# Kernel tuning notes

Measured on AMD Instinct MI355X. Metric: run time of the kernel, lower is better.

## Reference

```python
"""Hybrid bidirectional encoder layer: parallel RG-LRU + multi-head latent attention branches
merged by per-channel sigmoid gates, a memory cross-attention sub-layer, and a SwiGLU FFN.

Inputs:
  x         (BATCH, SEQ, D_MODEL) float32   residual stream
  mem       (BATCH, 256, D_MODEL) float32   fixed memory tokens
  positions (BATCH, SEQ) int32             absolute positions (used by the rotary key/query part of MLA)
  + all learned parameters (stacked with a leading DEPTH axis)
Output:
  (BATCH, SEQ, D_MODEL) float32
"""
import jax, jax.numpy as jnp
from jax import lax
import numpy as np

D_MODEL = 4096
BATCH = 2
SEQ = 8192
DEPTH = 1

MEM_LEN = 256
MEM_HEADS = 4
MEM_HEAD_DIM = 256
LRU_WIDTH = D_MODEL
LRU_HEADS = 16
LRU_BLOCK_W = LRU_WIDTH // LRU_HEADS
CONV_WIDTH = 4
LRU_C = 8.0
MLA_HEADS = 32
QK_NOPE = 128
QK_ROPE = 64
V_HEAD = 128
Q_LORA = 1024
KV_LORA = 512
ROPE_THETA = 10000.0
Q_BLOCK = 128
D_FF = -(-8 * D_MODEL // (3 * 256)) * 256
EPS = 1e-6

IN_SPLITS = (LRU_WIDTH, LRU_WIDTH, Q_LORA, KV_LORA, QK_ROPE, D_MODEL, D_MODEL)
IN_COLS = sum(IN_SPLITS)


def _rmsnorm(t, g):
    t32 = t.astype(jnp.float32)
    inv = lax.rsqrt(jnp.mean(t32 * t32, axis=-1, keepdims=True) + EPS)
    return (t32 * inv * g.astype(jnp.float32)).astype(t.dtype)


def _split_cols(t, sizes):
    idx = np.cumsum(sizes)[:-1].tolist()
    return jnp.split(t, idx, axis=-1)


def _rope_tables(positions):
    inv_freq = ROPE_THETA ** (-jnp.arange(0, QK_ROPE, 2, dtype=jnp.float32) / QK_ROPE)
    ang = positions.astype(jnp.float32)[..., None] * inv_freq
    return jnp.cos(ang)[:, :, None, :], jnp.sin(ang)[:, :, None, :]


def _apply_rope(t, cos, sin):
    t32 = t.astype(jnp.float32)
    t1, t2 = jnp.split(t32, 2, axis=-1)
    return jnp.concatenate([t1 * cos - t2 * sin, t2 * cos + t1 * sin], axis=-1).astype(t.dtype)


def _depthwise_conv_centred(t, w, b):
    left = CONV_WIDTH // 2
    right = CONV_WIDTH - 1 - left
    s = t.shape[1]
    tp = jnp.pad(t, ((0, 0), (left, right), (0, 0)))
    out = b.astype(t.dtype)
    for k in range(CONV_WIDTH):
        out = out + tp[:, k:k + s] * w[k]
    return out


def _scan_combine(c1, c2):
    a1, b1 = c1
    a2, b2 = c2
    return a1 * a2, a2 * b1 + b2


def _rg_lru(xc, wa, ba, wx, bx, lam, reverse):
    bsz, s, w = xc.shape
    xb = xc.reshape(bsz, s, LRU_HEADS, LRU_BLOCK_W)
    r = jax.nn.sigmoid(jnp.einsum('bsnd,nde->bsne', xb, wa) + ba).reshape(bsz, s, w)
    i = jax.nn.sigmoid(jnp.einsum('bsnd,nde->bsne', xb, wx) + bx).reshape(bsz, s, w)
    log_a = LRU_C * r.astype(jnp.float32) * jax.nn.log_sigmoid(lam.astype(jnp.float32))
    a = jnp.exp(log_a)
    mult = jnp.sqrt(-jnp.expm1(2.0 * log_a))
    pos = jnp.arange(s)
    first = (pos == (s - 1)) if reverse else (pos == 0)
    mult = jnp.where(first[None, :, None], 1.0, mult)
    bterm = mult * (i * xc).astype(jnp.float32)
    _, h = lax.associative_scan(_scan_combine, (a, bterm), reverse=reverse, axis=1)
    return h.astype(xc.dtype)


def _mla_attention(q, k, v):
    bsz, s, h, dqk = q.shape
    nblk = s // Q_BLOCK
    q = q * jnp.asarray((QK_NOPE + QK_ROPE) ** -0.5, q.dtype)
    qb = q.reshape(bsz, nblk, Q_BLOCK, h, dqk).transpose(1, 0, 2, 3, 4)

    def one_block(q_blk):
        sc = jnp.einsum('bqhd,bkhd->bhqk', q_blk, k, preferred_element_type=jnp.float32)
        p = jax.nn.softmax(sc, axis=-1)
        return jnp.einsum('bhqk,bkhd->bqhd', p.astype(v.dtype), v)

    o = lax.map(one_block, qb)
    return o.transpose(1, 0, 2, 3, 4).reshape(bsz, s, h * V_HEAD)


def setup_inputs(seed: int = 0) -> dict:
    key = jax.random.key(seed)
    ks = iter(jax.random.split(key, 48))
    L = DEPTH

    def nrm(shape, scale):
        return jax.random.normal(next(ks), shape, jnp.float32) * scale

    def gain(shape):
        return 1.0 + 0.01 * jax.random.normal(next(ks), shape, jnp.float32)

    def lru_lambda():
        a8 = jax.random.uniform(next(ks), (L, LRU_WIDTH), jnp.float32, 0.9, 0.999)
        a = a8 ** (1.0 / LRU_C)
        return jnp.log(a) - jnp.log1p(-a)

    x = jax.random.normal(next(ks), (BATCH, SEQ, D_MODEL), jnp.float32)
    mem = jax.random.normal(next(ks), (BATCH, MEM_LEN, D_MODEL), jnp.float32)
    offset = jax.random.randint(next(ks), (BATCH, 1), 0, 4096, dtype=jnp.int32)
    positions = offset + jnp.arange(SEQ, dtype=jnp.int32)[None, :]
    bw = LRU_BLOCK_W ** -0.5
    return {
        "x": x,
        "mem": mem,
        "positions": positions,
        "norm_mix": gain((L, D_MODEL)),
        "w_in": nrm((L, D_MODEL, IN_COLS), D_MODEL ** -0.5),
        "conv_w": nrm((L, CONV_WIDTH, LRU_WIDTH), CONV_WIDTH ** -0.5),
        "conv_b": nrm((L, LRU_WIDTH), 0.01),
        "lru_wa_f": nrm((L, LRU_HEADS, LRU_BLOCK_W, LRU_BLOCK_W), bw),
        "lru_ba_f": nrm((L, LRU_HEADS, LRU_BLOCK_W), 0.01),
        "lru_wx_f": nrm((L, LRU_HEADS, LRU_BLOCK_W, LRU_BLOCK_W), bw),
        "lru_bx_f": nrm((L, LRU_HEADS, LRU_BLOCK_W), 0.01),
        "lru_lam_f": lru_lambda(),
        "lru_wa_b": nrm((L, LRU_HEADS, LRU_BLOCK_W, LRU_BLOCK_W), bw),
        "lru_ba_b": nrm((L, LRU_HEADS, LRU_BLOCK_W), 0.01),
        "lru_wx_b": nrm((L, LRU_HEADS, LRU_BLOCK_W, LRU_BLOCK_W), bw),
        "lru_bx_b": nrm((L, LRU_HEADS, LRU_BLOCK_W), 0.01),
        "lru_lam_b": lru_lambda(),
        "q_a_norm": gain((L, Q_LORA)),
        "w_uq": nrm((L, Q_LORA, MLA_HEADS * (QK_NOPE + QK_ROPE)), Q_LORA ** -0.5),
        "kv_a_norm": gain((L, KV_LORA)),
        "w_ukv": nrm((L, KV_LORA, MLA_HEADS * (QK_NOPE + V_HEAD)), KV_LORA ** -0.5),
        "w_proj_lru": nrm((L, LRU_WIDTH, D_MODEL), LRU_WIDTH ** -0.5),
        "w_proj_mla": nrm((L, MLA_HEADS * V_HEAD, D_MODEL), (MLA_HEADS * V_HEAD) ** -0.5),
        "w_out": nrm((L, D_MODEL, D_MODEL), D_MODEL ** -0.5),
        "norm_mem_x": gain((L, D_MODEL)),
        "norm_mem_kv": gain((L, D_MODEL)),
        "w_mem_q": nrm((L, D_MODEL, MEM_HEADS * MEM_HEAD_DIM), D_MODEL ** -0.5),
        "w_mem_kv": nrm((L, D_MODEL, 2 * MEM_HEADS * MEM_HEAD_DIM), D_MODEL ** -0.5),
        "w_mem_o": nrm((L, MEM_HEADS * MEM_HEAD_DIM, D_MODEL), (MEM_HEADS * MEM_HEAD_DIM) ** -0.5),
        "norm_ffn": gain((L, D_MODEL)),
        "w_ffn_gate": nrm((L, D_MODEL, D_FF), D_MODEL ** -0.5),
        "w_ffn_up": nrm((L, D_MODEL, D_FF), D_MODEL ** -0.5),
        "w_ffn_down": nrm((L, D_FF, D_MODEL), D_FF ** -0.5),
        "norm_final": gain((D_MODEL,)),
    }


def reference(x, mem, positions, norm_mix, w_in, conv_w, conv_b,
              lru_wa_f, lru_ba_f, lru_wx_f, lru_bx_f, lru_lam_f,
              lru_wa_b, lru_ba_b, lru_wx_b, lru_bx_b, lru_lam_b,
              q_a_norm, w_uq, kv_a_norm, w_ukv,
              w_proj_lru, w_proj_mla, w_out,
              norm_mem_x, norm_mem_kv, w_mem_q, w_mem_kv, w_mem_o,
              norm_ffn, w_ffn_gate, w_ffn_up, w_ffn_down, norm_final):
    bsz, s, _ = x.shape
    cos, sin = _rope_tables(positions)

    for l in range(DEPTH):
        h = _rmsnorm(x, norm_mix[l])
        proj = h @ w_in[l]
        xa, ga, cq, ckv, krope, gate_a, gate_b = _split_cols(proj, IN_SPLITS)

        xc = _depthwise_conv_centred(xa, conv_w[l], conv_b[l])
        y_lru = (_rg_lru(xc, lru_wa_f[l], lru_ba_f[l], lru_wx_f[l], lru_bx_f[l], lru_lam_f[l], False)
                 + _rg_lru(xc, lru_wa_b[l], lru_ba_b[l], lru_wx_b[l], lru_bx_b[l], lru_lam_b[l], True))
        y_a = jax.nn.gelu(ga) * y_lru

        q = (_rmsnorm(cq, q_a_norm[l]) @ w_uq[l]).reshape(bsz, s, MLA_HEADS, QK_NOPE + QK_ROPE)
        q_nope, q_rope = jnp.split(q, [QK_NOPE], axis=-1)
        q_rope = _apply_rope(q_rope, cos, sin)
        kv = (_rmsnorm(ckv, kv_a_norm[l]) @ w_ukv[l]).reshape(bsz, s, MLA_HEADS, QK_NOPE + V_HEAD)
        k_nope, v = jnp.split(kv, [QK_NOPE], axis=-1)
        k_rope = _apply_rope(krope[:, :, None, :], cos, sin)
        k_rope = jnp.broadcast_to(k_rope, (bsz, s, MLA_HEADS, QK_ROPE))
        qh = jnp.concatenate([q_nope, q_rope], axis=-1)
        kh = jnp.concatenate([k_nope, k_rope], axis=-1)
        y_b = _mla_attention(qh, kh, v)

        merged = (jax.nn.sigmoid(gate_a) * (y_a @ w_proj_lru[l])
                  + jax.nn.sigmoid(gate_b) * (y_b @ w_proj_mla[l]))
        x = x + merged @ w_out[l]

        hq = _rmsnorm(x, norm_mem_x[l])
        hm = _rmsnorm(mem, norm_mem_kv[l])
        mq = (hq @ w_mem_q[l]).reshape(bsz, s, MEM_HEADS, MEM_HEAD_DIM)
        mk, mv = jnp.split((hm @ w_mem_kv[l]).reshape(bsz, -1, MEM_HEADS, 2 * MEM_HEAD_DIM), 2, axis=-1)
        sc = jnp.einsum('bqhd,bkhd->bhqk', mq * jnp.asarray(MEM_HEAD_DIM ** -0.5, mq.dtype), mk,
                        preferred_element_type=jnp.float32)
        p = jax.nn.softmax(sc, axis=-1).astype(mv.dtype)
        mo = jnp.einsum('bhqk,bkhd->bqhd', p, mv).reshape(bsz, s, MEM_HEADS * MEM_HEAD_DIM)
        x = x + mo @ w_mem_o[l]

        hf = _rmsnorm(x, norm_ffn[l])
        x = x + (jax.nn.silu(hf @ w_ffn_gate[l]) * (hf @ w_ffn_up[l])) @ w_ffn_down[l]

    return _rmsnorm(x, norm_final)
```

## Files before the change

### kernel.hip

```cpp
#include <hip/hip_runtime.h>
#include <cstdio>
#include <cstdint>

#define LAS __attribute__((address_space(3)))
#define GAS __attribute__((address_space(1)))
typedef unsigned short bf16_t;
typedef short bf16x8 __attribute__((ext_vector_type(8)));
typedef short s16x4 __attribute__((ext_vector_type(4)));
typedef float f32x2 __attribute__((ext_vector_type(2)));
typedef float f32x4 __attribute__((ext_vector_type(4)));
typedef float f32x16 __attribute__((ext_vector_type(16)));
typedef unsigned u32x2 __attribute__((ext_vector_type(2)));
typedef unsigned u32x4 __attribute__((ext_vector_type(4)));

#ifndef MK_PER_PHASE
#define MK_PER_PHASE 0
#endif

constexpr int BATCH = 2, SEQ = 8192, DM = 4096, M = BATCH * SEQ;
constexpr int NH = 32, DFF = 11008;
constexpr int IN_COLS = 17984, IN_PAD = 18176;
constexpr float EPS = 1e-6f;
constexpr int NWAVES = 8;
constexpr int NPHASE = 18;
constexpr int SCAN_L = 128, SCAN_NC = SEQ / SCAN_L;

constexpr size_t MiB = 1u << 20;
constexpr size_t WS_CTL = 0, CTL_ZERO_BYTES = 1 * MiB;
constexpr size_t WS_CS = 1 * MiB;
constexpr size_t WS_HM = 5 * MiB;
constexpr size_t WS_MK = 9 * MiB;
constexpr size_t WS_MV = 10 * MiB;
constexpr size_t WS_INVQ = 11 * MiB;
constexpr size_t WS_INVKV = 11 * MiB + 256 * 1024;
constexpr size_t WS_C2 = 11 * MiB + 512 * 1024;
constexpr size_t WS_AGG = 12 * MiB;
constexpr size_t WS_PART1 = 20 * MiB, WS_PART2 = 24 * MiB;
constexpr size_t WS_W = 33 * MiB;
constexpr size_t WS_WIN = WS_W;
constexpr size_t WS_WG = WS_WIN + 142 * MiB;
constexpr size_t WS_WUQ = WS_WG + 8 * MiB;
constexpr size_t WS_WUKV = WS_WUQ + 12 * MiB;
constexpr size_t WS_WPL = WS_WUKV + 8 * MiB;
constexpr size_t WS_WPM = WS_WPL + 32 * MiB;
constexpr size_t WS_WO = WS_WPM + 32 * MiB;
constexpr size_t WS_WMQ = WS_WO + 32 * MiB;
constexpr size_t WS_WMKV = WS_WMQ + 8 * MiB;
constexpr size_t WS_WMO = WS_WMKV + 16 * MiB;
constexpr size_t WS_WGU = WS_WMO + 8 * MiB;
constexpr size_t WS_WD = WS_WGU + 172 * MiB;
constexpr size_t WS_A0 = WS_WD + 86 * MiB;
constexpr size_t PLANE = 128 * MiB;
constexpr size_t WS_A1 = WS_A0 + PLANE, WS_A2 = WS_A1 + PLANE, WS_A3 = WS_A2 + PLANE, WS_A4 = WS_A3 + PLANE, WS_A5 = WS_A4 + PLANE;
constexpr size_t WS_END = WS_A5 + PLANE;
static_assert(WS_A0 == 589 * MiB && WS_END == 1357 * MiB, "ws map");
constexpr size_t DO_D0 = 0, DO_D1 = PLANE;
constexpr size_t DO_CQ = DO_D1, DO_CKV = DO_D1 + 32 * MiB, DO_KRP = DO_D1 + 48 * MiB, DO_KR = DO_D1 + 50 * MiB, DO_QR = DO_D1 + 64 * MiB;

constexpr int CW_BAR = 4096, CW_SUB = 8192;

constexpr int RING_BYTES = 131072;
constexpr int LDSCTL_OFF = RING_BYTES, MISC_OFF = LDSCTL_OFF + 320;
constexpr int LDS_BYTES = 147456;

__device__ const float INV_FREQ[32] = {
    1.000000000e+00f, 7.498942018e-01f, 5.623413324e-01f, 4.216965139e-01f, 3.162277639e-01f, 2.371373773e-01f, 1.778279394e-01f, 1.333521456e-01f,
    1.000000015e-01f, 7.498942316e-02f, 5.623413250e-02f, 4.216964915e-02f, 3.162277490e-02f, 2.371373773e-02f, 1.778279431e-02f, 1.333521400e-02f,
    9.999999776e-03f, 7.498942316e-03f, 5.623413250e-03f, 4.216964822e-03f, 3.162277630e-03f, 2.371373819e-03f, 1.778279431e-03f, 1.333521446e-03f,
    1.000000047e-03f, 7.498941850e-04f, 5.623413017e-04f, 4.216965172e-04f, 3.162277571e-04f, 2.371373703e-04f, 1.778279402e-04f, 1.333521504e-04f};

typedef __bf16 bf16x2_t __attribute__((ext_vector_type(2)));
__device__ __forceinline__ unsigned cvt_pk_bf16(float lo, float hi) { const f32x2 v = {lo, hi}; const bf16x2_t b = __builtin_convertvector(v, bf16x2_t); return __builtin_bit_cast(unsigned, b); }
__device__ __forceinline__ float bf_lo(unsigned w) { return __uint_as_float(w << 16); }
__device__ __forceinline__ float bf_hi(unsigned w) { return __uint_as_float(w & 0xffff0000u); }
__device__ __forceinline__ float bf2f(bf16_t b) { return __uint_as_float((unsigned)b << 16); }
__device__ __forceinline__ unsigned f2bf(float f) { unsigned u = __builtin_bit_cast(unsigned, f); return (u + 0x7fffu + ((u >> 16) & 1u)) >> 16; }
__device__ __forceinline__ unsigned pk2(float lo, float hi) { return f2bf(lo) | (f2bf(hi) << 16); }
__device__ __forceinline__ float sigm(float z) { return __builtin_amdgcn_rcpf(1.f + __builtin_amdgcn_exp2f(-1.4426950408889634f * z)); }
__device__ __forceinline__ f32x4 mult_of(const f32x4 a) {
    f32x4 m;
#pragma unroll
    for (int i = 0; i < 4; ++i) m[i] = __builtin_amdgcn_sqrtf(fmaxf(1.f - a[i] * a[i], 0.f));
    return m; }
__device__ __forceinline__ float gelu_tanh(float x) { const float u = 0.7978845608028654f * (x + 0.044715f * x * x * x); return x * sigm(2.f * u); }
__device__ __forceinline__ float silu(float x) { return x * sigm(x); }
__device__ __forceinline__ float wave_sum(float v) {
#pragma unroll
    for (int o = 1; o < 64; o <<= 1) v += __shfl_xor(v, o);
    return v;
}
__device__ __forceinline__ int lane_id() { int l; asm volatile("v_mbcnt_lo_u32_b32 %0, -1, 0\n\tv_mbcnt_hi_u32_b32 %0, -1, %0" : "=v"(l)); return l; }
__device__ __forceinline__ int fresh_tid(int wave) { int t = wave * 64 + lane_id(); asm volatile("" : "+v"(t)); return t; }
#define LDS_WAIT() asm volatile("s_waitcnt lgkmcnt(0)" ::: "memory")
#define VM_WAIT() asm volatile("s_waitcnt vmcnt(0)" ::: "memory")

namespace pg8 {
constexpr int BM = 256, BK = 64, HALF = 128, HTB = HALF * BK * 2, STAGE_BYTES = 8 * HTB, NXCD = 8, WGM = 8;
__host__ __device__ __forceinline__ int lds_byte(int r, int c) { const int st = (r >> 4) * 2 + (c >> 5), rr = r & 15, cc = c & 31, ob = rr * 64 + cc * 2; return st * 1024 + (ob ^ (((ob >> 9) & 1) << 5)); }
__host__ __device__ __forceinline__ void stage_rc(int b, int& R, int& C) { const int st = b / 1024, sb = b % 1024, swz = sb ^ (((sb >> 9) & 1) << 5); R = (st >> 1) * 16 + swz / 64; C = (st & 1) * 32 + (swz % 64) / 2; }
__host__ __device__ __forceinline__ int perm32(int rho) { const int n = rho >> 4, i = rho & 15; return 8 * (i >> 2) + 4 * n + (i & 3); }

struct Unit { int pm, pn; };
struct Gemm { const bf16_t* A; const bf16_t* Bt; int M, N, K, lda, ldb, a_shift, a_mask; };

struct StaticOrder {
    int nM, nN, nwg, G, c;
    __host__ __device__ void init(int M_, int N_, int G_, int c_) { nM = M_ / BM; nN = N_ / BM; nwg = nM * nN; G = G_; c = c_; }
    __host__ __device__ bool next(int i, Unit& u) const {
        const long L = (long)i * G + c; if (L >= nwg) return false;
        int wgid = (int)L; { const int q = nwg / NXCD, r = nwg % NXCD, xcd = wgid % NXCD, off = wgid / NXCD; wgid = (xcd < r ? xcd * (q + 1) : r * (q + 1) + (xcd - r) * q) + off; }
        const int nig = WGM * nN, gid = wgid / nig, fm = gid * WGM, gsz = (nM - fm) < WGM ? (nM - fm) : WGM;
        u.pm = fm + ((wgid % nig) % gsz); u.pn = (wgid % nig) / gsz; return true;
    }
};

typedef f32x4 Acc[2][2][4][2];

__device__ __forceinline__ u32x4 pack8(f32x4 v0, f32x4 v1) { u32x4 w; w.x = cvt_pk_bf16(v0[0], v0[1]); w.y = cvt_pk_bf16(v0[2], v0[3]); w.z = cvt_pk_bf16(v1[0], v1[1]); w.w = cvt_pk_bf16(v1[2], v1[3]); return w; }

template <int ACT  >
__device__ __forceinline__ void store_tile_bf16(const Acc& acc, bf16_t* dst, int ldc, int colt, int ncol, int pm, int wr, int wc, int fr, int fq, const float* rowscale) {
    const int row0 = pm * BM + wr * 64 + fr, cl = wc * 32 + 8 * fq;
#pragma unroll
    for (int ai = 0; ai < 2; ++ai)
#pragma unroll
        for (int m = 0; m < 4; ++m) { const int row = row0 + ai * HALF + m * 16; bf16_t* rowp = dst + (size_t)row * ldc + colt + cl;
            const float rs = rowscale ? rowscale[row] : 1.f;
#pragma unroll
            for (int bj = 0; bj < 2; ++bj) { if (bj * HALF + cl < ncol) { f32x4 v0 = acc[ai][bj][m][0], v1 = acc[ai][bj][m][1];
                if (ACT == 1) {
#pragma unroll
                    for (int i = 0; i < 4; ++i) { v0[i] = gelu_tanh(v0[i]); v1[i] = gelu_tanh(v1[i]); } }
                if (ACT == 2) {
#pragma unroll
                    for (int i = 0; i < 4; ++i) { v0[i] = sigm(v0[i]); v1[i] = sigm(v1[i]); } }
                v0 = v0 * rs; v1 = v1 * rs;
                *(u32x4*)(rowp + bj * HALF) = pack8(v0, v1); } } }
}

struct EpiInProj { static constexpr bool PERM = true;
    bf16_t *XA, *GGA, *SA, *SB, *CQ, *CKV, *KRP;
    __device__ __forceinline__ void operator()(const Acc& acc, const Unit& u, int wr, int wc, int fr, int fq) const {
// ... 627 lines not shown
    f32x4 gv[16]; u32x4 v[8], vn[8];
#pragma unroll
    for (int j = 0; j < 8; ++j) { gv[2 * j] = ((const GAS f32x4*)g)[2 * (64 * j + lane)]; gv[2 * j + 1] = ((const GAS f32x4*)g)[2 * (64 * j + lane) + 1]; }
#pragma unroll
    for (int j = 0; j < 8; ++j) v[j] = ((const GAS u32x4*)(src + (size_t)m * DM))[64 * j + lane];
    for (;;) {
        const int mn = m + NGW; const bool hn = mn < rows;
        if (hn) {
#pragma unroll
            for (int j = 0; j < 8; ++j) vn[j] = ((const GAS u32x4*)(src + (size_t)mn * DM))[64 * j + lane]; }
        asm volatile("" ::: "memory");
        float s = 0.f; f32x4 f[16];
#pragma unroll
        for (int j = 0; j < 8; ++j) { f[2 * j] = (f32x4){bf_lo(v[j].x), bf_hi(v[j].x), bf_lo(v[j].y), bf_hi(v[j].y)}; f[2 * j + 1] = (f32x4){bf_lo(v[j].z), bf_hi(v[j].z), bf_lo(v[j].w), bf_hi(v[j].w)}; }
#pragma unroll
        for (int j = 0; j < 16; ++j) s += (f[j].x * f[j].x + f[j].y * f[j].y) + (f[j].z * f[j].z + f[j].w * f[j].w);
        const float inv = __builtin_amdgcn_rsqf(wave_sum(s) * (1.f / DM) + EPS);
        GAS f32x4* o = (GAS f32x4*)(dst + (size_t)m * DM);
#pragma unroll
        for (int j = 0; j < 8; ++j) { __builtin_nontemporal_store(f[2 * j] * inv * gv[2 * j], &o[2 * (64 * j + lane)]); __builtin_nontemporal_store(f[2 * j + 1] * inv * gv[2 * j + 1], &o[2 * (64 * j + lane) + 1]); }
        if (!hn) break;
#pragma unroll
        for (int j = 0; j < 8; ++j) v[j] = vn[j];
        m = mn;
    }
}
__device__ __forceinline__ void inv_rows(const Frame& F, const float* part, float* inv, float cmul) {
    for (int row = blockIdx.x * (NWAVES * 64) + FTID; row < M; row += F.G * NWAVES * 64) { const GAS f32x4* p = (const GAS f32x4*)(part + (size_t)row * 64); float s = 0.f;
#pragma unroll
        for (int j = 0; j < 16; ++j) { const f32x4 t = p[j]; s += (t.x + t.y) + (t.z + t.w); }
        inv[row] = cmul * __builtin_amdgcn_rsqf(s * (1.f / DM) + EPS); }
}

constexpr int NDEF = 3 * 11008 + 3 * 4096 + 2 * 1024;
__device__ __forceinline__ void cvt_deferred(const Args& a, unsigned char* ws, int it, LAS unsigned* tile, int lane) {
    if (it < 11008)      cvt_item64((const float*)a.in[30], DFF, DM, DFF / 64, (bf16_t*)(ws + WS_WGU), MAP_FG, 0, (const float*)a.in[29], tile, it, lane);
    else if (it < 22016) cvt_item64((const float*)a.in[31], DFF, DM, DFF / 64, (bf16_t*)(ws + WS_WGU), MAP_FU, 0, (const float*)a.in[29], tile, it - 11008, lane);
    else if (it < 33024) cvt_item64((const float*)a.in[32], DM, DFF, DM / 64, (bf16_t*)(ws + WS_WD), MAP_ID, 0, nullptr, tile, it - 22016, lane);
    else if (it < 37120) cvt_item64((const float*)a.in[21], DM, DM, DM / 64, (bf16_t*)(ws + WS_WPL), MAP_ID, 0, nullptr, tile, it - 33024, lane);
    else if (it < 41216) cvt_item64((const float*)a.in[22], DM, DM, DM / 64, (bf16_t*)(ws + WS_WPM), MAP_ID, 0, nullptr, tile, it - 37120, lane);
    else if (it < 45312) cvt_item64((const float*)a.in[23], DM, DM, DM / 64, (bf16_t*)(ws + WS_WO), MAP_ID, 0, nullptr, tile, it - 41216, lane);
    else if (it < 46336) cvt_item64((const float*)a.in[26], 1024, DM, 1024 / 64, (bf16_t*)(ws + WS_WMQ), MAP_ID, 0, (const float*)a.in[24], tile, it - 45312, lane);
    else                 cvt_item64((const float*)a.in[28], DM, 1024, DM / 64, (bf16_t*)(ws + WS_WMO), MAP_ID, 0, nullptr, tile, it - 46336, lane);
}

__global__ void __launch_bounds__(NWAVES * 64, 2) mk_fwd(Args args) {
    extern __shared__ __attribute__((aligned(16))) unsigned char lds[];
    Frame F;
    F.lds = (LAS unsigned char*)lds;
    constexpr int SWI_UNITS = (M / 256) * (2 * DFF / 256); const bool TAILCVT = (SWI_UNITS % (int)gridDim.x) != 0;
    volatile LAS unsigned* MISC = (volatile LAS unsigned*)(F.lds + MISC_OFF);
    F.wave = __builtin_amdgcn_readfirstlane((int)threadIdx.x >> 6);
    F.G = gridDim.x; { const int bx = blockIdx.x; F.vcu = (F.G % 8 == 0) ? (bx % 8) * (F.G / 8) + bx / 8 : bx; }
    unsigned char* ws = args.ws; unsigned char* dob = (unsigned char*)args.out;
    unsigned* ctl = (unsigned*)(ws + WS_CTL);
    for (int u = FTID; u < (LDS_BYTES - LDSCTL_OFF) / 4; u += NWAVES * 64) ((LAS unsigned*)(F.lds + LDSCTL_OFF))[u] = 0u;
    __syncthreads();
#if MK_PER_PHASE
    XcdBarrier bar; bar.bar = ctl + CW_BAR; bar.x = 0; bar.st = nullptr;
#define GRID_BAR() do { } while (0)
#else
    XcdBarrier bar = xcd_barrier_post(ctl + CW_BAR, MISC + 8, F.wave);
#define GRID_BAR() xcd_barrier(bar, F.wave)
#endif
    const int lo = args.ph_lo, hi = args.ph_hi;
#define IN(k) (lo <= (k) && (k) < hi)
#define SEAM(k) do { if (IN(k) && IN((k) + 1)) GRID_BAR(); } while (0)
    const int gw = F.vcu * NWAVES + F.wave, NGW = F.G * NWAVES;

    const float* x = (const float*)args.in[0];
    float* CS = (float*)(ws + WS_CS); bf16_t* HM = (bf16_t*)(ws + WS_HM); bf16_t* MK = (bf16_t*)(ws + WS_MK); bf16_t* MV = (bf16_t*)(ws + WS_MV);
    float* INVQ = (float*)(ws + WS_INVQ); float* INVKV = (float*)(ws + WS_INVKV); float* C2 = (float*)(ws + WS_C2); float* AGG = (float*)(ws + WS_AGG);
    bf16_t* WIN = (bf16_t*)(ws + WS_WIN); bf16_t* WG = (bf16_t*)(ws + WS_WG); bf16_t* WUQ = (bf16_t*)(ws + WS_WUQ); bf16_t* WUKV = (bf16_t*)(ws + WS_WUKV);
    bf16_t* WPL = (bf16_t*)(ws + WS_WPL); bf16_t* WPM = (bf16_t*)(ws + WS_WPM); bf16_t* WO = (bf16_t*)(ws + WS_WO); bf16_t* WMQ = (bf16_t*)(ws + WS_WMQ);
    bf16_t* WMKV = (bf16_t*)(ws + WS_WMKV); bf16_t* WMO = (bf16_t*)(ws + WS_WMO); bf16_t* WGU = (bf16_t*)(ws + WS_WGU); bf16_t* WD = (bf16_t*)(ws + WS_WD);
    bf16_t* A0 = (bf16_t*)(ws + WS_A0); bf16_t* A1 = (bf16_t*)(ws + WS_A1); bf16_t* A2 = (bf16_t*)(ws + WS_A2); bf16_t* A3 = (bf16_t*)(ws + WS_A3); bf16_t* A4 = (bf16_t*)(ws + WS_A4); bf16_t* A5 = (bf16_t*)(ws + WS_A5);
    bf16_t* D0 = (bf16_t*)(dob + DO_D0); bf16_t* D1 = (bf16_t*)(dob + DO_D1);
    bf16_t* H = D0;
    bf16_t* XA = A0; bf16_t* GGA = A1; bf16_t* SA = A2; bf16_t* SB = A3;
    bf16_t* CQ = (bf16_t*)(dob + DO_CQ); bf16_t* CKV = (bf16_t*)(dob + DO_CKV); bf16_t* KRP = (bf16_t*)(dob + DO_KRP); bf16_t* KR = (bf16_t*)(dob + DO_KR); bf16_t* QR = (bf16_t*)(dob + DO_QR);
    bf16_t* XC = WIN;
    bf16_t* QN = A4; bf16_t* KN = A5; bf16_t* VV = D0; bf16_t* YB = A4; bf16_t* T2 = A3;
    bf16_t* RF = D0; bf16_t* BTF = D1; bf16_t* RB = A0; bf16_t* BTB = A5;
    bf16_t* YA = XC  ; bf16_t* MRG = A3; bf16_t* XS = A0; bf16_t* MQ = A2; bf16_t* MO = A2 + (size_t)M * 1024; bf16_t* ACT = A3;
    float* PART1 = (float*)(ws + WS_PART1); float* PART2 = (float*)(ws + WS_PART2); float* INV1 = INVQ; float* INV2 = INVKV;

    if (IN(0)) {
        LAS unsigned* tile = (LAS unsigned*)(F.lds + F.wave * 16384);
        const int lane = FLANE;
        int base = 0;
#define CVT_JOB(SRC, LD, KK, NSRC, DST, MAP, KS) do { const int nblk_ = (NSRC) / 64, nit_ = ((KK) / 64) * nblk_; \
            for (int it = (gw - base % NGW + NGW) % NGW; it < nit_; it += NGW) cvt_item64((const float*)(SRC), (LD), (KK), nblk_, (DST), (MAP), 0, (KS), tile, it, lane); base += nit_; } while (0)
        CVT_JOB(args.in[4], IN_COLS, DM, IN_COLS, WIN, MAP_IN, nullptr);
        CVT_JOB(args.in[18], 6144, 1024, 6144, WUQ, MAP_UQ, (const float*)args.in[17]);
        CVT_JOB(args.in[20], 8192, 512, 8192, WUKV, MAP_UKV, (const float*)args.in[19]);
        CVT_JOB(args.in[27], 2048, DM, 2048, WMKV, MAP_MKV, nullptr);
#undef CVT_JOB
        for (int it = (gw - base % NGW + NGW) % NGW; it < 64 * 16; it += NGW) { const int mat = it >> 4, sub = it & 15, mi = mat >> 4, head = mat & 15, dir = mi >> 1, gate = mi & 1, nb = sub & 3;
            const float* w = (const float*)args.in[dir ? (gate ? 14 : 12) : (gate ? 9 : 7)] + (size_t)head * 65536;
            cvt_item64(w, 256, 256, 4, WG, MAP_ID, dir * 8192 + head * 512 + (nb >> 1) * 256 + gate * 128 + (nb & 1) * 64 - nb * 64, nullptr, tile, sub, lane); }
        for (size_t i = (size_t)blockIdx.x * 512 + FTID; i < (size_t)(IN_PAD - IN_COLS) * DM / 8; i += (size_t)F.G * 512) ((GAS u32x4*)(WIN + (size_t)IN_COLS * DM))[i] = (u32x4){0u, 0u, 0u, 0u};
        rms_rows<false>(F, x, (const float*)args.in[3], H, M);
        rms_rows<false>(F, (const float*)args.in[1], (const float*)args.in[25], HM, BATCH * 256);
        const int* pos = (const int*)args.in[2];
        for (int i = blockIdx.x * (NWAVES * 64) + FTID; i < M * 32; i += F.G * NWAVES * 64) {
            const int row = i >> 5, j = i & 31; const float ang = (float)pos[row] * INV_FREQ[j];
            const double t = (double)ang * 0.15915494309189535; const float fr = (float)(t - floor(t));
            CS[2 * (size_t)i] = __builtin_amdgcn_cosf(fr); CS[2 * (size_t)i + 1] = __builtin_amdgcn_sinf(fr);
        }
        for (int i = blockIdx.x * (NWAVES * 64) + FTID; i < 2 * DM; i += F.G * NWAVES * 64) {
            const float lam = ((const float*)args.in[i < DM ? 11 : 16])[i & (DM - 1)];
            C2[i] = -8.0f * log1pf(expf(-lam)) * 1.4426950408889634f;
            const int c = i & (DM - 1);
            if (i < DM) { C2[2 * DM + c] = ((const float*)args.in[8])[c]; C2[3 * DM + c] = ((const float*)args.in[10])[c]; }
            else { C2[4 * DM + c] = ((const float*)args.in[13])[c]; C2[5 * DM + c] = ((const float*)args.in[15])[c]; }
        }
    }
    SEAM(0);
    if (IN(1)) {
        { pg8::Gemm g{H, WIN, M, IN_PAD, DM, DM, DM, 0, 0}; pg8::StaticOrder S; S.init(M, IN_PAD, F.G, (int)blockIdx.x);
          pg8::EpiInProj E{XA, GGA, SA, SB, CQ, CKV, KRP};
          pg8::gemm_phase<pg8::EpiInProj>(F.lds, g, S, E, F.wave); }
        { pg8::Gemm g{HM, WMKV, 512, 2048, DM, DM, DM, 0, 0}; pg8::StaticOrder S; S.init(512, 2048, F.G, (int)((blockIdx.x + 64) % F.G));
          pg8::EpiSplit E{MK, MV, 4, 1024, nullptr};
          pg8::gemm_phase<pg8::EpiSplit>(F.lds, g, S, E, F.wave); }
    }
    SEAM(1);
    if (IN(2)) {
        for (int m = gw; m < M; m += NGW) {
            const GAS u32x4* cq = (const GAS u32x4*)(CQ + (size_t)m * 1024) + FLANE; float s = 0.f;
#pragma unroll
            for (int j = 0; j < 2; ++j) { const u32x4 w = cq[64 * j]; float a;
                a = bf_lo(w.x); s += a * a; a = bf_hi(w.x); s += a * a; a = bf_lo(w.y); s += a * a; a = bf_hi(w.y); s += a * a;
                a = bf_lo(w.z); s += a * a; a = bf_hi(w.z); s += a * a; a = bf_lo(w.w); s += a * a; a = bf_hi(w.w); s += a * a; }
            s = wave_sum(s);
            float s2 = 0.f; { const u32x4 w = ((const GAS u32x4*)(CKV + (size_t)m * 512))[FLANE]; float a;
                a = bf_lo(w.x); s2 += a * a; a = bf_hi(w.x); s2 += a * a; a = bf_lo(w.y); s2 += a * a; a = bf_hi(w.y); s2 += a * a;
                a = bf_lo(w.z); s2 += a * a; a = bf_hi(w.z); s2 += a * a; a = bf_lo(w.w); s2 += a * a; a = bf_hi(w.w); s2 += a * a; }
            s2 = wave_sum(s2);
            if (FLANE == 0) { INVQ[m] = (0.07216878364870322f * 1.4426950408889634f) / sqrtf(s * (1.f / 1024.f) + EPS); INVKV[m] = 1.0f / sqrtf(s2 * (1.f / 512.f) + EPS); }
            if (FLANE < 32) { const float t1 = bf2f(KRP[(size_t)m * 64 + FLANE]), t2 = bf2f(KRP[(size_t)m * 64 + 32 + FLANE]);
                const float c = CS[((size_t)m * 32 + FLANE) * 2], sn = CS[((size_t)m * 32 + FLANE) * 2 + 1];
                ((GAS unsigned*)(KR + (size_t)m * 64))[FLANE] = cvt_pk_bf16(t1 * c - t2 * sn, t2 * c + t1 * sn); }
        }
        { const int seg = gw & 7, lane = FLANE, ch0 = seg * 512 + lane * 8; const float* cw = (const float*)args.in[5]; const float* cb = (const float*)args.in[6];
          float w[4][8], bsv[8];
#pragma unroll
          for (int k = 0; k < 4; ++k)
#pragma unroll
              for (int i = 0; i < 8; ++i) w[k][i] = cw[k * DM + ch0 + i];
#pragma unroll
          for (int i = 0; i < 8; ++i) bsv[i] = cb[ch0 + i];
          for (int rb = gw >> 3; rb < M / 64; rb += NGW >> 3) { const int r0 = rb * 64, s0 = r0 & (SEQ - 1);
              const u32x4 z4 = {0u, 0u, 0u, 0u};
              u32x4 pm2 = s0 >= 2 ? *(const GAS u32x4*)(XA + (size_t)(r0 - 2) * DM + ch0) : z4, pm1 = s0 >= 1 ? *(const GAS u32x4*)(XA + (size_t)(r0 - 1) * DM + ch0) : z4;
              u32x4 cur = *(const GAS u32x4*)(XA + (size_t)r0 * DM + ch0);
              for (int t0 = 0; t0 < 64; t0 += 8) { u32x4 nx[8];
#pragma unroll
                  for (int i = 0; i < 8; ++i) { const int s = s0 + t0 + i + 1; nx[i] = s < SEQ ? *(const GAS u32x4*)(XA + (size_t)(r0 + t0 + i + 1) * DM + ch0) : z4; }
#pragma unroll
                  for (int i = 0; i < 8; ++i) { const u32x4 tp[4] = {pm2, pm1, cur, nx[i]}; float o[8];
#pragma unroll
                      for (int c = 0; c < 8; ++c) o[c] = bsv[c];
#pragma unroll
                      for (int k = 0; k < 4; ++k) { const u32x4 v = tp[k];
                          o[0] += w[k][0] * bf_lo(v.x); o[1] += w[k][1] * bf_hi(v.x); o[2] += w[k][2] * bf_lo(v.y); o[3] += w[k][3] * bf_hi(v.y);
                          o[4] += w[k][4] * bf_lo(v.z); o[5] += w[k][5] * bf_hi(v.z); o[6] += w[k][6] * bf_lo(v.w); o[7] += w[k][7] * bf_hi(v.w); }
                      u32x4 ow; ow.x = cvt_pk_bf16(o[0], o[1]); ow.y = cvt_pk_bf16(o[2], o[3]); ow.z = cvt_pk_bf16(o[4], o[5]); ow.w = cvt_pk_bf16(o[6], o[7]);
                      *(GAS u32x4*)(XC + (size_t)(r0 + t0 + i) * DM + ch0) = ow;
                      pm2 = pm1; pm1 = cur; cur = nx[i]; } } } }
    }
    SEAM(2);
    if (IN(3)) {
        { pg8::Gemm g{CQ, WUQ, M, 6144, 1024, 1024, 1024, 0, 0}; pg8::StaticOrder S; S.init(M, 6144, F.G, (int)blockIdx.x);
          pg8::EpiQ E{QN, QR, INVQ, CS};
          pg8::gemm_phase<pg8::EpiQ>(F.lds, g, S, E, F.wave); }
        { pg8::Gemm g{CKV, WUKV, M, 8192, 512, 512, 512, 0, 0}; pg8::StaticOrder S; S.init(M, 8192, F.G, (int)blockIdx.x);
          pg8::EpiSplit E{KN, VV, 16, DM, INVKV};
          pg8::gemm_phase<pg8::EpiSplit>(F.lds, g, S, E, F.wave); }
    }
    SEAM(3);
    if (IN(4)) {
        const int ndef4 = TAILCVT ? NDEF - 11008 : NDEF;
        const int nunits = BATCH * NH * (SEQ / 256), nslots = (nunits + F.G - 1) / F.G, ips = (ndef4 + NGW * nslots - 1) / (NGW * nslots); int slot = 0;
        for (int L = F.vcu; L < nunits; L += F.G, ++slot) {
            const int bh = L >> 5, qb = L & 31, b = bh >> 5, h = bh & 31; const size_t r0 = (size_t)b * SEQ + (size_t)qb * 256, k0 = (size_t)b * SEQ;
            att::attn_unit_dma<att::Cfg<2, 1, 3, 0, DM, 2048, DM, 64, DM, DM, SEQ>>(QN + r0 * DM + h * 128, QR + r0 * 2048 + h * 64, KN + k0 * DM + h * 128, KR + k0 * 64,
                                       VV + k0 * DM + h * 128, YB + r0 * DM + h * 128, 8.0f * 1.4426950408889634f, (char*)lds, F.lds, F.wave);
            __syncthreads();
            { LAS unsigned* tile = (LAS unsigned*)(F.lds + F.wave * 16384); const int lane = FLANE;
              for (int i = 0; i < ips; ++i) { const int u = gw + NGW * (slot * ips + i); if (u < ndef4) cvt_deferred(args, ws, (TAILCVT && u >= 22016) ? u + 11008 : u, tile, lane); } }
        }
        __syncthreads();
    }
    SEAM(4);
    if (IN(5)) {
        { pg8::Gemm g{XC, WG, M, 16384, 256, DM, 256, 1, 15}; pg8::StaticOrder S; S.init(M, 16384, F.G, (int)blockIdx.x);
          pg8::EpiGates E{XC, ws, dob, C2};
          pg8::gemm_phase<pg8::EpiGates>(F.lds, g, S, E, F.wave); }
    }
    SEAM(5);
    const int NSC = (F.G % 8 == 0) ? ((F.G * 5 / 16) & ~7) : F.G * 5 / 16, NGE = F.G - NSC;
    const bool scanrole = (int)blockIdx.x >= NGE; const int sgw = ((int)blockIdx.x - NGE) * NWAVES + F.wave, SNGW = NSC * NWAVES;
    if (IN(6) && !scanrole) {
        pg8::Gemm g{YB, WPM, M, DM, DM, DM, DM, 0, 0}; pg8::StaticOrder S; S.init(M, DM, NGE, (int)blockIdx.x);
        pg8::EpiGateMul<false> E{SB, T2};
        pg8::gemm_phase<pg8::EpiGateMul<false>>(F.lds, g, S, E, F.wave);
    }
    if (IN(6) && scanrole) {
        const int lane = FLANE;
        for (int it = sgw; it < 2 * BATCH * SCAN_NC * 16; it += SNGW) {
            const int chg = it & 15, ck = (it >> 4) & (SCAN_NC - 1), b = (it >> 10) & 1, dir = it >> 11, ch = chg * 256 + lane * 4;
            const bf16_t* Rp = dir ? RB : RF; const bf16_t* Bp = dir ? BTB : BTF;
            const f32x4 cc = *(const GAS f32x4*)(C2 + dir * DM + ch);
            f32x4 P = {1.f, 1.f, 1.f, 1.f}, hh = {0.f, 0.f, 0.f, 0.f};
            const size_t rowb = (size_t)b * SEQ + (size_t)ck * SCAN_L;
            const bool head = dir ? ck == SCAN_NC - 1 : ck == 0;
            for (int t0 = 0; t0 < SCAN_L; t0 += 32) { u32x2 rw[32], bw[32];
#pragma unroll
                for (int i = 0; i < 32; ++i) { const size_t row = rowb + (dir ? SCAN_L - 1 - (t0 + i) : t0 + i); rw[i] = *(const GAS u32x2*)(Rp + row * DM + ch); bw[i] = *(const GAS u32x2*)(Bp + row * DM + ch); }
#pragma unroll
                for (int i = 0; i < 32; ++i) {
                    f32x4 a; a.x = __builtin_amdgcn_exp2f(cc.x * bf_lo(rw[i].x)); a.y = __builtin_amdgcn_exp2f(cc.y * bf_hi(rw[i].x)); a.z = __builtin_amdgcn_exp2f(cc.z * bf_lo(rw[i].y)); a.w = __builtin_amdgcn_exp2f(cc.w * bf_hi(rw[i].y));
                    f32x4 bt = {bf_lo(bw[i].x), bf_hi(bw[i].x), bf_lo(bw[i].y), bf_hi(bw[i].y)};
                    if (!(head && t0 == 0 && i == 0)) bt = bt * mult_of(a);
                    P = P * a; hh = a * hh + bt; } }
            GAS f32x4* ag = (GAS f32x4*)(AGG + ((((size_t)dir * BATCH + b) * SCAN_NC + ck) * DM + ch) * 2);
            ag[0] = (f32x4){P.x, hh.x, P.y, hh.y}; ag[1] = (f32x4){P.z, hh.z, P.w, hh.w};
        }
    }
    if (IN(6) && scanrole && IN(7)) {
        asm volatile("s_waitcnt vmcnt(0)" ::: "memory"); __syncthreads();
        if (F.wave == 0 && lane_id() == 0) { unsigned* sb_ = ctl + CW_SUB;
            __builtin_amdgcn_fence(__ATOMIC_RELEASE, "agent"); asm volatile("s_waitcnt vmcnt(0)" ::: "memory");
            (void)xb_add(sb_, 1u);
            XB_SPIN(xb_ld(sb_) < (unsigned)NSC, ctl + CW_BAR);
            __builtin_amdgcn_fence(__ATOMIC_ACQUIRE, "agent"); asm volatile("s_waitcnt vmcnt(0)" ::: "memory"); }
        __syncthreads();
    }
    if (!(IN(6) && IN(7))) SEAM(6);
    if (IN(7) && (scanrole || !IN(6))) {
        const int lane = FLANE;
        const int gw7 = IN(6) ? sgw : gw, ngw7 = IN(6) ? SNGW : NGW;
        for (int it = gw7; it < BATCH * SCAN_NC * 16; it += ngw7) {
            const int chg = it & 15, ck = (it >> 4) & (SCAN_NC - 1), b = it >> 10, ch = chg * 256 + lane * 4;
            f32x4 cf = {0.f, 0.f, 0.f, 0.f}, cbk = {0.f, 0.f, 0.f, 0.f};
            for (int k = 0; k < ck; ++k) { const GAS f32x4* ag = (const GAS f32x4*)(AGG + ((((size_t)0 * BATCH + b) * SCAN_NC + k) * DM + ch) * 2); const f32x4 u0 = ag[0], u1 = ag[1];
                cf.x = u0.x * cf.x + u0.y; cf.y = u0.z * cf.y + u0.w; cf.z = u1.x * cf.z + u1.y; cf.w = u1.z * cf.w + u1.w; }
            for (int k = SCAN_NC - 1; k > ck; --k) { const GAS f32x4* ag = (const GAS f32x4*)(AGG + ((((size_t)1 * BATCH + b) * SCAN_NC + k) * DM + ch) * 2); const f32x4 u0 = ag[0], u1 = ag[1];
                cbk.x = u0.x * cbk.x + u0.y; cbk.y = u0.z * cbk.y + u0.w; cbk.z = u1.x * cbk.z + u1.y; cbk.w = u1.z * cbk.w + u1.w; }
            const f32x4 ccf = *(const GAS f32x4*)(C2 + ch), ccb = *(const GAS f32x4*)(C2 + DM + ch);
            const size_t rowb = (size_t)b * SEQ + (size_t)ck * SCAN_L;
            f32x4 hh = cbk;
            for (int t0 = SCAN_L - 32; t0 >= 0; t0 -= 32) { u32x2 rw[32], bw[32];
#pragma unroll
                for (int i = 0; i < 32; ++i) { const size_t row = rowb + t0 + 31 - i; rw[i] = *(const GAS u32x2*)(RB + row * DM + ch); bw[i] = *(const GAS u32x2*)(BTB + row * DM + ch); }
#pragma unroll
                for (int i = 0; i < 32; ++i) { const size_t row = rowb + t0 + 31 - i;
                    f32x4 a; a.x = __builtin_amdgcn_exp2f(ccb.x * bf_lo(rw[i].x)); a.y = __builtin_amdgcn_exp2f(ccb.y * bf_hi(rw[i].x)); a.z = __builtin_amdgcn_exp2f(ccb.z * bf_lo(rw[i].y)); a.w = __builtin_amdgcn_exp2f(ccb.w * bf_hi(rw[i].y));
                    f32x4 bt = {bf_lo(bw[i].x), bf_hi(bw[i].x), bf_lo(bw[i].y), bf_hi(bw[i].y)};
                    if (!(ck == SCAN_NC - 1 && t0 == SCAN_L - 32 && i == 0)) bt = bt * mult_of(a);
                    hh = a * hh + bt;
                    u32x2 ow; ow.x = cvt_pk_bf16(hh.x, hh.y); ow.y = cvt_pk_bf16(hh.z, hh.w); *(GAS u32x2*)(YA + row * DM + ch) = ow; } }
            VM_WAIT();
            hh = cf;
            for (int t0 = 0; t0 < SCAN_L; t0 += 16) { u32x2 rw[16], bw[16], yw[16], gg2[16];
#pragma unroll
                for (int i = 0; i < 16; ++i) { const size_t row = rowb + t0 + i; rw[i] = *(const GAS u32x2*)(RF + row * DM + ch); bw[i] = *(const GAS u32x2*)(BTF + row * DM + ch);
                    yw[i] = *(const GAS u32x2*)(YA + row * DM + ch); gg2[i] = *(const GAS u32x2*)(GGA + row * DM + ch); }
#pragma unroll
                for (int i = 0; i < 16; ++i) { const size_t row = rowb + t0 + i;
                    f32x4 a; a.x = __builtin_amdgcn_exp2f(ccf.x * bf_lo(rw[i].x)); a.y = __builtin_amdgcn_exp2f(ccf.y * bf_hi(rw[i].x)); a.z = __builtin_amdgcn_exp2f(ccf.z * bf_lo(rw[i].y)); a.w = __builtin_amdgcn_exp2f(ccf.w * bf_hi(rw[i].y));
                    f32x4 bt = {bf_lo(bw[i].x), bf_hi(bw[i].x), bf_lo(bw[i].y), bf_hi(bw[i].y)};
                    if (!(ck == 0 && t0 == 0 && i == 0)) bt = bt * mult_of(a);
                    hh = a * hh + bt;
                    const f32x4 hb = {bf_lo(yw[i].x), bf_hi(yw[i].x), bf_lo(yw[i].y), bf_hi(yw[i].y)}, gg = {bf_lo(gg2[i].x), bf_hi(gg2[i].x), bf_lo(gg2[i].y), bf_hi(gg2[i].y)};
                    const f32x4 y = gg * (hh + hb);
                    u32x2 ow; ow.x = cvt_pk_bf16(y.x, y.y); ow.y = cvt_pk_bf16(y.z, y.w); *(GAS u32x2*)(YA + row * DM + ch) = ow; } }
        }
    }
    SEAM(7);
    if (IN(8)) {
        pg8::Gemm g{YA, WPL, M, DM, DM, DM, DM, 0, 0}; pg8::StaticOrder S; S.init(M, DM, F.G, (int)blockIdx.x);
        pg8::EpiGateMul<true> E{SA, MRG};
        pg8::gemm_phase<pg8::EpiGateMul<true>>(F.lds, g, S, E, F.wave);
    }
    SEAM(8);
    if (IN(9)) {
        pg8::Gemm g{MRG, WO, M, DM, DM, DM, DM, 0, 0}; pg8::StaticOrder S; S.init(M, DM, F.G, (int)blockIdx.x);
        pg8::EpiResidBf<true, true> E{x, XS, PART1};
        pg8::gemm_phase<pg8::EpiResidBf<true, true>>(F.lds, g, S, E, F.wave);
    }
    SEAM(9);
    if (IN(10)) inv_rows(F, PART1, INV1, 0.0625f * 1.4426950408889634f);
    SEAM(10);
    if (IN(11)) {
        pg8::Gemm g{XS, WMQ, M, 1024, DM, DM, DM, 0, 0}; pg8::StaticOrder S; S.init(M, 1024, F.G, (int)blockIdx.x);
        pg8::EpiSplit E{MQ, MQ, 1 << 20, 1024, INV1};
        pg8::gemm_phase<pg8::EpiSplit>(F.lds, g, S, E, F.wave);
    }
    SEAM(11);
    if (IN(12)) {
        for (int L = F.vcu; L < BATCH * 4 * 2 * (SEQ / 256); L += F.G) {
            const int grp = L >> 5, qb = L & 31, b = grp >> 3, mh = (grp >> 1) & 3, vh = grp & 1; const size_t r0 = (size_t)b * SEQ + (size_t)qb * 256, k0 = (size_t)b * 256;
            att::attn_unit<att::Cfg<4, 0, 0, 0, 1024, 1024, 1024, 1024, 1024, 1024, 256>>(MQ + r0 * 1024 + mh * 256, MQ, MK + k0 * 1024 + mh * 256, MK,
                                        MV + k0 * 1024 + mh * 256 + vh * 128, MO + r0 * 1024 + mh * 256 + vh * 128, 8.0f * 1.4426950408889634f, (char*)lds, F.wave);
        }
        __syncthreads();
    }
    SEAM(12);
    if (IN(13)) {
        pg8::Gemm g{MO, WMO, M, DM, 1024, 1024, 1024, 0, 0}; pg8::StaticOrder S; S.init(M, DM, F.G, (int)blockIdx.x);
        pg8::EpiResidBf<false, true> E{nullptr, XS, PART2};
        pg8::gemm_phase<pg8::EpiResidBf<false, true>>(F.lds, g, S, E, F.wave);
    }
    SEAM(13);
    if (IN(14)) inv_rows(F, PART2, INV2, 1.f);
    SEAM(14);
    if (IN(15)) {
        pg8::Gemm g{XS, WGU, M, 2 * DFF, DM, DM, DM, 0, 0}; pg8::StaticOrder S; S.init(M, 2 * DFF, F.G, (int)blockIdx.x);
        pg8::EpiSwiglu E{ACT, INV2};
        pg8::gemm_phase<pg8::EpiSwiglu>(F.lds, g, S, E, F.wave);
        if (TAILCVT && (int)blockIdx.x >= SWI_UNITS % F.G) {
            __syncthreads();
            LAS unsigned* tile = (LAS unsigned*)(F.lds + F.wave * 16384); const int lane = FLANE, rem = SWI_UNITS % F.G, nw = (F.G - rem) * NWAVES;
            for (int it = ((int)blockIdx.x - rem) * NWAVES + F.wave; it < 11008; it += nw) cvt_deferred(args, ws, 22016 + it, tile, lane); }
    }
    SEAM(15);
    if (IN(16)) {
        pg8::Gemm g{ACT, WD, M, DM, DFF, DFF, DFF, 0, 0}; pg8::StaticOrder S; S.init(M, DM, F.G, (int)blockIdx.x);
        pg8::EpiResidBf<false, false> E{nullptr, XS, nullptr};
        pg8::gemm_phase<pg8::EpiResidBf<false, false>>(F.lds, g, S, E, F.wave);
    }
    SEAM(16);
    if (IN(17)) rms_rows_bf(F, XS, (const float*)args.in[33], args.out, M);
#undef IN
#undef SEAM
}

extern "C" void kernel_launch(void* const* d_in, const int* in_sizes, int n_in, void* d_out, int out_size, void* d_ws, size_t ws_size, hipStream_t stream) {
    static int grid = 0;
    if (grid == 0) {
        if (n_in != 34 || in_sizes[0] != M * DM || out_size != M * DM || ws_size < WS_END) {
            fprintf(stderr, "kernel_launch: shape/workspace mismatch: n_in %d in0 %d out %d ws %zu (need %zu); nothing launched\n", n_in, n_in > 0 ? in_sizes[0] : -1, out_size, ws_size, (size_t)WS_END);
            grid = -1; return; }
        int dev = 0, cus = 0, per_cu = 0;
        if (hipGetDevice(&dev) != hipSuccess || hipDeviceGetAttribute(&cus, hipDeviceAttributeMultiprocessorCount, dev) != hipSuccess) { grid = -1; return; }
        if (hipFuncSetAttribute((const void*)mk_fwd, hipFuncAttributeMaxDynamicSharedMemorySize, LDS_BYTES) != hipSuccess) { fprintf(stderr, "kernel_launch: hipFuncSetAttribute failed\n"); grid = -1; return; }
        if (hipOccupancyMaxActiveBlocksPerMultiprocessor(&per_cu, (const void*)mk_fwd, NWAVES * 64, LDS_BYTES) != hipSuccess || per_cu < 1)
            fprintf(stderr, "kernel_launch: note: occupancy query reports %d workgroups per CU\n", per_cu);
        (void)hipGetLastError();
        grid = cus;
    }
    if (grid < 0) return;
// ... 13 lines not shown
```

Measured before the change: 11.22 ms.

## Drop GEMM/scan role split; run MLA projection GEMM before gates, scans on all CUs

Removes the concurrent partition where some workgroups ran the MLA output-projection GEMM while the rest ran the RG-LRU chunk scans with a sub-barrier. The WPM GEMM now runs in phase 5 before the gate GEMM, and phases 6 and 7 use every workgroup with an ordinary grid barrier between them. The scan loops also shrink their per-iteration load batches (32 to 16 and 16 to 8 rows), and YA is moved from the XC buffer to A4. This gives up the overlap of GEMM with scan in exchange for simpler synchronisation, full-grid scan parallelism and lower register pressure in the scan loops.

```diff
diff --git a/kernel.hip b/kernel.hip
--- a/kernel.hip
+++ b/kernel.hip
@@ -57,7 +57,7 @@
 constexpr size_t DO_D0 = 0, DO_D1 = PLANE;
 constexpr size_t DO_CQ = DO_D1, DO_CKV = DO_D1 + 32 * MiB, DO_KRP = DO_D1 + 48 * MiB, DO_KR = DO_D1 + 50 * MiB, DO_QR = DO_D1 + 64 * MiB;
 
-constexpr int CW_BAR = 4096, CW_SUB = 8192;
+constexpr int CW_BAR = 4096;
 
 constexpr int RING_BYTES = 131072;
 constexpr int LDSCTL_OFF = RING_BYTES, MISC_OFF = LDSCTL_OFF + 320;
@@ -851,7 +851,7 @@
     bf16_t* XC = WIN;
     bf16_t* QN = A4; bf16_t* KN = A5; bf16_t* VV = D0; bf16_t* YB = A4; bf16_t* T2 = A3;
     bf16_t* RF = D0; bf16_t* BTF = D1; bf16_t* RB = A0; bf16_t* BTB = A5;
-    bf16_t* YA = XC  ; bf16_t* MRG = A3; bf16_t* XS = A0; bf16_t* MQ = A2; bf16_t* MO = A2 + (size_t)M * 1024; bf16_t* ACT = A3;
+    bf16_t* YA = A4; bf16_t* MRG = A3; bf16_t* XS = A0; bf16_t* MQ = A2; bf16_t* MO = A2 + (size_t)M * 1024; bf16_t* ACT = A3;
     float* PART1 = (float*)(ws + WS_PART1); float* PART2 = (float*)(ws + WS_PART2); float* INV1 = INVQ; float* INV2 = INVKV;
 
     if (IN(0)) {
@@ -964,32 +964,28 @@
     }
     SEAM(4);
     if (IN(5)) {
+        { pg8::Gemm g{YB, WPM, M, DM, DM, DM, DM, 0, 0}; pg8::StaticOrder S; S.init(M, DM, F.G, (int)blockIdx.x);
+          pg8::EpiGateMul<false> E{SB, T2};
+          pg8::gemm_phase<pg8::EpiGateMul<false>>(F.lds, g, S, E, F.wave); }
         { pg8::Gemm g{XC, WG, M, 16384, 256, DM, 256, 1, 15}; pg8::StaticOrder S; S.init(M, 16384, F.G, (int)blockIdx.x);
           pg8::EpiGates E{XC, ws, dob, C2};
           pg8::gemm_phase<pg8::EpiGates>(F.lds, g, S, E, F.wave); }
     }
     SEAM(5);
-    const int NSC = (F.G % 8 == 0) ? ((F.G * 5 / 16) & ~7) : F.G * 5 / 16, NGE = F.G - NSC;
-    const bool scanrole = (int)blockIdx.x >= NGE; const int sgw = ((int)blockIdx.x - NGE) * NWAVES + F.wave, SNGW = NSC * NWAVES;
-    if (IN(6) && !scanrole) {
-        pg8::Gemm g{YB, WPM, M, DM, DM, DM, DM, 0, 0}; pg8::StaticOrder S; S.init(M, DM, NGE, (int)blockIdx.x);
-        pg8::EpiGateMul<false> E{SB, T2};
-        pg8::gemm_phase<pg8::EpiGateMul<false>>(F.lds, g, S, E, F.wave);
-    }
-    if (IN(6) && scanrole) {
+    if (IN(6)) {
         const int lane = FLANE;
-        for (int it = sgw; it < 2 * BATCH * SCAN_NC * 16; it += SNGW) {
+        for (int it = gw; it < 2 * BATCH * SCAN_NC * 16; it += NGW) {
             const int chg = it & 15, ck = (it >> 4) & (SCAN_NC - 1), b = (it >> 10) & 1, dir = it >> 11, ch = chg * 256 + lane * 4;
             const bf16_t* Rp = dir ? RB : RF; const bf16_t* Bp = dir ? BTB : BTF;
             const f32x4 cc = *(const GAS f32x4*)(C2 + dir * DM + ch);
             f32x4 P = {1.f, 1.f, 1.f, 1.f}, hh = {0.f, 0.f, 0.f, 0.f};
             const size_t rowb = (size_t)b * SEQ + (size_t)ck * SCAN_L;
             const bool head = dir ? ck == SCAN_NC - 1 : ck == 0;
-            for (int t0 = 0; t0 < SCAN_L; t0 += 32) { u32x2 rw[32], bw[32];
-#pragma unroll
-                for (int i = 0; i < 32; ++i) { const size_t row = rowb + (dir ? SCAN_L - 1 - (t0 + i) : t0 + i); rw[i] = *(const GAS u32x2*)(Rp + row * DM + ch); bw[i] = *(const GAS u32x2*)(Bp + row * DM + ch); }
-#pragma unroll
-                for (int i = 0; i < 32; ++i) {
+            for (int t0 = 0; t0 < SCAN_L; t0 += 16) { u32x2 rw[16], bw[16];
+#pragma unroll
+                for (int i = 0; i < 16; ++i) { const size_t row = rowb + (dir ? SCAN_L - 1 - (t0 + i) : t0 + i); rw[i] = *(const GAS u32x2*)(Rp + row * DM + ch); bw[i] = *(const GAS u32x2*)(Bp + row * DM + ch); }
+#pragma unroll
+                for (int i = 0; i < 16; ++i) {
                     f32x4 a; a.x = __builtin_amdgcn_exp2f(cc.x * bf_lo(rw[i].x)); a.y = __builtin_amdgcn_exp2f(cc.y * bf_hi(rw[i].x)); a.z = __builtin_amdgcn_exp2f(cc.z * bf_lo(rw[i].y)); a.w = __builtin_amdgcn_exp2f(cc.w * bf_hi(rw[i].y));
                     f32x4 bt = {bf_lo(bw[i].x), bf_hi(bw[i].x), bf_lo(bw[i].y), bf_hi(bw[i].y)};
                     if (!(head && t0 == 0 && i == 0)) bt = bt * mult_of(a);
@@ -998,20 +994,10 @@
             ag[0] = (f32x4){P.x, hh.x, P.y, hh.y}; ag[1] = (f32x4){P.z, hh.z, P.w, hh.w};
         }
     }
-    if (IN(6) && scanrole && IN(7)) {
-        asm volatile("s_waitcnt vmcnt(0)" ::: "memory"); __syncthreads();
-        if (F.wave == 0 && lane_id() == 0) { unsigned* sb_ = ctl + CW_SUB;
-            __builtin_amdgcn_fence(__ATOMIC_RELEASE, "agent"); asm volatile("s_waitcnt vmcnt(0)" ::: "memory");
-            (void)xb_add(sb_, 1u);
-            XB_SPIN(xb_ld(sb_) < (unsigned)NSC, ctl + CW_BAR);
-            __builtin_amdgcn_fence(__ATOMIC_ACQUIRE, "agent"); asm volatile("s_waitcnt vmcnt(0)" ::: "memory"); }
-        __syncthreads();
-    }
-    if (!(IN(6) && IN(7))) SEAM(6);
-    if (IN(7) && (scanrole || !IN(6))) {
+    SEAM(6);
+    if (IN(7)) {
         const int lane = FLANE;
-        const int gw7 = IN(6) ? sgw : gw, ngw7 = IN(6) ? SNGW : NGW;
-        for (int it = gw7; it < BATCH * SCAN_NC * 16; it += ngw7) {
+        for (int it = gw; it < BATCH * SCAN_NC * 16; it += NGW) {
             const int chg = it & 15, ck = (it >> 4) & (SCAN_NC - 1), b = it >> 10, ch = chg * 256 + lane * 4;
             f32x4 cf = {0.f, 0.f, 0.f, 0.f}, cbk = {0.f, 0.f, 0.f, 0.f};
             for (int k = 0; k < ck; ++k) { const GAS f32x4* ag = (const GAS f32x4*)(AGG + ((((size_t)0 * BATCH + b) * SCAN_NC + k) * DM + ch) * 2); const f32x4 u0 = ag[0], u1 = ag[1];
@@ -1021,24 +1007,24 @@
             const f32x4 ccf = *(const GAS f32x4*)(C2 + ch), ccb = *(const GAS f32x4*)(C2 + DM + ch);
             const size_t rowb = (size_t)b * SEQ + (size_t)ck * SCAN_L;
             f32x4 hh = cbk;
-            for (int t0 = SCAN_L - 32; t0 >= 0; t0 -= 32) { u32x2 rw[32], bw[32];
-#pragma unroll
-                for (int i = 0; i < 32; ++i) { const size_t row = rowb + t0 + 31 - i; rw[i] = *(const GAS u32x2*)(RB + row * DM + ch); bw[i] = *(const GAS u32x2*)(BTB + row * DM + ch); }
-#pragma unroll
-                for (int i = 0; i < 32; ++i) { const size_t row = rowb + t0 + 31 - i;
+            for (int t0 = SCAN_L - 16; t0 >= 0; t0 -= 16) { u32x2 rw[16], bw[16];
+#pragma unroll
+                for (int i = 0; i < 16; ++i) { const size_t row = rowb + t0 + 15 - i; rw[i] = *(const GAS u32x2*)(RB + row * DM + ch); bw[i] = *(const GAS u32x2*)(BTB + row * DM + ch); }
+#pragma unroll
+                for (int i = 0; i < 16; ++i) { const size_t row = rowb + t0 + 15 - i;
                     f32x4 a; a.x = __builtin_amdgcn_exp2f(ccb.x * bf_lo(rw[i].x)); a.y = __builtin_amdgcn_exp2f(ccb.y * bf_hi(rw[i].x)); a.z = __builtin_amdgcn_exp2f(ccb.z * bf_lo(rw[i].y)); a.w = __builtin_amdgcn_exp2f(ccb.w * bf_hi(rw[i].y));
                     f32x4 bt = {bf_lo(bw[i].x), bf_hi(bw[i].x), bf_lo(bw[i].y), bf_hi(bw[i].y)};
-                    if (!(ck == SCAN_NC - 1 && t0 == SCAN_L - 32 && i == 0)) bt = bt * mult_of(a);
+                    if (!(ck == SCAN_NC - 1 && t0 == SCAN_L - 16 && i == 0)) bt = bt * mult_of(a);
                     hh = a * hh + bt;
                     u32x2 ow; ow.x = cvt_pk_bf16(hh.x, hh.y); ow.y = cvt_pk_bf16(hh.z, hh.w); *(GAS u32x2*)(YA + row * DM + ch) = ow; } }
             VM_WAIT();
             hh = cf;
-            for (int t0 = 0; t0 < SCAN_L; t0 += 16) { u32x2 rw[16], bw[16], yw[16], gg2[16];
-#pragma unroll
-                for (int i = 0; i < 16; ++i) { const size_t row = rowb + t0 + i; rw[i] = *(const GAS u32x2*)(RF + row * DM + ch); bw[i] = *(const GAS u32x2*)(BTF + row * DM + ch);
+            for (int t0 = 0; t0 < SCAN_L; t0 += 8) { u32x2 rw[8], bw[8], yw[8], gg2[8];
+#pragma unroll
+                for (int i = 0; i < 8; ++i) { const size_t row = rowb + t0 + i; rw[i] = *(const GAS u32x2*)(RF + row * DM + ch); bw[i] = *(const GAS u32x2*)(BTF + row * DM + ch);
                     yw[i] = *(const GAS u32x2*)(YA + row * DM + ch); gg2[i] = *(const GAS u32x2*)(GGA + row * DM + ch); }
 #pragma unroll
-                for (int i = 0; i < 16; ++i) { const size_t row = rowb + t0 + i;
+                for (int i = 0; i < 8; ++i) { const size_t row = rowb + t0 + i;
                     f32x4 a; a.x = __builtin_amdgcn_exp2f(ccf.x * bf_lo(rw[i].x)); a.y = __builtin_amdgcn_exp2f(ccf.y * bf_hi(rw[i].x)); a.z = __builtin_amdgcn_exp2f(ccf.z * bf_lo(rw[i].y)); a.w = __builtin_amdgcn_exp2f(ccf.w * bf_hi(rw[i].y));
                     f32x4 bt = {bf_lo(bw[i].x), bf_hi(bw[i].x), bf_lo(bw[i].y), bf_hi(bw[i].y)};
                     if (!(ck == 0 && t0 == 0 && i == 0)) bt = bt * mult_of(a);
```

New measurement: 11.09 ms, median of 2. No clear change (-1.2%).
